# Kernel optimization log

Measured on AMD Instinct MI355X. Metric: run time of the kernel, lower is better.

The kernel has to match this reference:

```python
import math
import jax
import jax.numpy as jnp
from jax import lax
import numpy as np

D_MODEL = 1024
BATCH = 16
SEQ = 2048
DEPTH = 2

GRID_W = 64
CTX_LEN = 256
Q_BLOCK = 128
ROPE_THETA = 10000.0
EPS = 1e-6
N_MOD = 9

HEAD_DIM = 64
GROUP_WIDTH = D_MODEL // 4
N_HEADS_A = GROUP_WIDTH // HEAD_DIM
N_KV_A = N_HEADS_A // 2
GQA_GROUP = N_HEADS_A // N_KV_A
N_HEADS_C = GROUP_WIDTH // HEAD_DIM
DIFF_DIM = HEAD_DIM // 2
DIFF_VDIM = HEAD_DIM
GMLP_GROUPS = GROUP_WIDTH // HEAD_DIM
GMLP_GROUP_DIM = HEAD_DIM
GMLP_WIDTH = GROUP_WIDTH
CHUNK = 128
CONV_CH = GROUP_WIDTH
CONV_K = 31
D_FF = ((8 * D_MODEL // 3 + 127) // 128) * 128

IN_SPLITS = (
    N_HEADS_A * HEAD_DIM,
    N_HEADS_C * 2 * DIFF_DIM,
    N_KV_A * HEAD_DIM,
    N_KV_A * HEAD_DIM,
    N_HEADS_C * 2 * DIFF_DIM,
    N_HEADS_C * DIFF_VDIM,
    2 * GMLP_WIDTH,
    2 * CONV_CH,
)
IN_COLS = sum(IN_SPLITS)
KV_LO = IN_SPLITS[0] + IN_SPLITS[1]
KV_HI = KV_LO + sum(IN_SPLITS[2:6])


def rms_norm(x, g):
    x32 = x.astype(jnp.float32)
    y = x32 * lax.rsqrt(jnp.mean(x32 * x32, axis=-1, keepdims=True) + EPS)
    return y.astype(x.dtype) * g


def split_cols(x, sizes):
    return jnp.split(x, np.cumsum(sizes)[:-1].tolist(), axis=-1)


def adaln(cvec, w, b):
    m = jax.nn.silu(cvec) @ w + b
    return m.reshape(m.shape[:-1] + (N_MOD, 1, D_MODEL))


def modulate(h, g, mod, i):
    return rms_norm(h, g) * (1 + mod[..., i + 1, :, :]) + mod[..., i, :, :]


def swiglu(x, w_in, w_out):
    a, b = jnp.split(x @ w_in, 2, axis=-1)
    return (jax.nn.silu(a) * b) @ w_out


def axial_rope_tables(row, col, head_dim):
    quarter = head_dim // 4
    inv = ROPE_THETA ** (-jnp.arange(quarter, dtype=jnp.float32) / quarter)
    ang = jnp.concatenate([row.astype(jnp.float32)[:, None] * inv,
                           col.astype(jnp.float32)[:, None] * inv], axis=-1)
    return jnp.cos(ang), jnp.sin(ang)


def apply_rope(x, cos, sin):
    x1, x2 = jnp.split(x, 2, axis=-1)
    cos = cos.astype(x.dtype)
    sin = sin.astype(x.dtype)
    return jnp.concatenate([x1 * cos - x2 * sin, x1 * sin + x2 * cos], axis=-1)


def sweep_query_blocks(fn, q):
    n, d = q.shape[-2], q.shape[-1]
    qb = jnp.moveaxis(q.reshape(q.shape[:-2] + (n // Q_BLOCK, Q_BLOCK, d)), -3, 0)
    out = jnp.moveaxis(lax.map(fn, qb), 0, -3)
    return out.reshape(out.shape[:-3] + (n, out.shape[-1]))


def to_heads(x, n_heads, d):
    b, n, _ = x.shape
    return x.reshape(b, n, n_heads, d).transpose(0, 2, 1, 3)


def gqa_q_heads(q, g):
    b, n, _ = q.shape
    q = rms_norm(q.reshape(b, n, N_KV_A, GQA_GROUP, HEAD_DIM), g)
    return q.transpose(0, 2, 3, 1, 4)


def gqa_attend(q, k, v):
    s = jnp.einsum('bkgqd,bksd->bkgqs', q, k) * HEAD_DIM ** -0.5
    p = jax.nn.softmax(s.astype(jnp.float32), axis=-1).astype(v.dtype)
    return jnp.einsum('bkgqs,bksd->bkgqd', p, v)


def merge_gqa(o):
    b, kv, g, n, d = o.shape
    return o.transpose(0, 3, 1, 2, 4).reshape(b, n, kv * g * d)


def diff_qk_heads(x):
    b, n, _ = x.shape
    return x.reshape(b, n, N_HEADS_C, 2, DIFF_DIM).transpose(0, 2, 3, 1, 4)


def diff_lambda(lp, lam_init):
    lp = lp.astype(jnp.float32)
    return jnp.exp(jnp.sum(lp[0] * lp[1])) - jnp.exp(jnp.sum(lp[2] * lp[3])) + lam_init


def diff_attend(q, k, v, lam):
    s = jnp.einsum('bhcqd,bhcsd->bhcqs', q, k) * DIFF_DIM ** -0.5
    p = jax.nn.softmax(s.astype(jnp.float32), axis=-1)
    a = (p[:, :, 0] - lam * p[:, :, 1]).astype(v.dtype)
    return jnp.einsum('bhqs,bhsd->bhqd', a, v)


def diff_finish(o, g_sub, lam_init):
    o = rms_norm(o, g_sub) * (1.0 - lam_init)
    b, h, n, d = o.shape
    return o.transpose(0, 2, 1, 3).reshape(b, n, h * d)


def chunk_gmlp(uv, g_v, w_s, b_s):
    u, v = jnp.split(jax.nn.gelu(uv), 2, axis=-1)
    v = rms_norm(v, g_v)
    b, n, _ = v.shape
    vb = v.reshape(b, n // CHUNK, CHUNK, GMLP_GROUPS, GMLP_GROUP_DIM)
    mixed = jnp.einsum('gpq,bcqgd->bcpgd', w_s, vb) + jnp.transpose(b_s)[:, :, None]
    return u * mixed.reshape(b, n, GMLP_WIDTH)


def conformer_conv(glu_in, w_dw, b_dw, g_n):
    a, gate = jnp.split(glu_in, 2, axis=-1)
    y = a * jax.nn.sigmoid(gate)
    y = lax.conv_general_dilated(
        y, w_dw[:, None, :], window_strides=(1,), padding=[(CONV_K // 2, CONV_K // 2)],
        dimension_numbers=('NWC', 'WIO', 'NWC'), feature_group_count=CONV_CH) + b_dw
    return jax.nn.silu(rms_norm(y, g_n))


def setup_inputs(seed: int = 0) -> dict:
    key = jax.random.key(seed)
    ks = jax.random.split(key, 24)
    f32 = jnp.float32

    def nrm(k, shape, scale):
        return jax.random.normal(k, shape, f32) * scale

    return {
        "x": nrm(ks[0], (BATCH, SEQ, D_MODEL), 1.0),
        "c": nrm(ks[1], (BATCH, D_MODEL), 1.0),
        "ctx": nrm(ks[2], (BATCH, CTX_LEN, D_MODEL), 1.0),
        "c_ctx": nrm(ks[3], (D_MODEL,), 1.0),
        "w_ada": nrm(ks[4], (DEPTH, D_MODEL, N_MOD * D_MODEL), 0.5 * D_MODEL ** -0.5),
        "b_ada": nrm(ks[5], (DEPTH, N_MOD * D_MODEL), 0.02),
        "g_norm": 1.0 + nrm(ks[6], (DEPTH, 3, D_MODEL), 0.02),
        "w_ff1_in": nrm(ks[7], (DEPTH, D_MODEL, 2 * D_FF), D_MODEL ** -0.5),
        "w_ff1_out": nrm(ks[8], (DEPTH, D_FF, D_MODEL), D_FF ** -0.5),
        "w_ff2_in": nrm(ks[9], (DEPTH, D_MODEL, 2 * D_FF), D_MODEL ** -0.5),
        "w_ff2_out": nrm(ks[10], (DEPTH, D_FF, D_MODEL), D_FF ** -0.5),
        "w_in": nrm(ks[11], (DEPTH, D_MODEL, IN_COLS), D_MODEL ** -0.5),
        "w_out": nrm(ks[12], (DEPTH, D_MODEL, D_MODEL), D_MODEL ** -0.5),
        "g_q_a": 1.0 + nrm(ks[13], (DEPTH, HEAD_DIM), 0.02),
        "g_k_a": 1.0 + nrm(ks[14], (DEPTH, HEAD_DIM), 0.02),
        "lam_c": nrm(ks[15], (DEPTH, 4, DIFF_DIM), 0.1),
        "g_sub_c": 1.0 + nrm(ks[16], (DEPTH, DIFF_VDIM), 0.02),
        "g_v_b": 1.0 + nrm(ks[17], (DEPTH, GMLP_WIDTH), 0.02),
        "w_s_b": nrm(ks[18], (DEPTH, GMLP_GROUPS, CHUNK, CHUNK), CHUNK ** -0.5),
        "b_s_b": 1.0 + nrm(ks[19], (DEPTH, GMLP_GROUPS, CHUNK), 0.02),
        "w_dw_d": nrm(ks[20], (DEPTH, CONV_K, CONV_CH), CONV_K ** -0.5),
        "b_dw_d": nrm(ks[21], (DEPTH, CONV_CH), 0.02),
        "g_conv_d": 1.0 + nrm(ks[22], (DEPTH, CONV_CH), 0.02),
        "g_final": 1.0 + nrm(ks[23], (D_MODEL,), 0.02),
    }


def reference(x, c, ctx, c_ctx, w_ada, b_ada, g_norm, w_ff1_in, w_ff1_out, w_ff2_in,
              w_ff2_out, w_in, w_out, g_q_a, g_k_a, lam_c, g_sub_c, g_v_b, w_s_b, b_s_b,
              w_dw_d, b_dw_d, g_conv_d, g_final):
    n = x.shape[1]
    rows = n // GRID_W
    row = jnp.repeat(jnp.arange(rows, dtype=jnp.int32), GRID_W)
    col = jnp.tile(jnp.arange(GRID_W, dtype=jnp.int32), rows)
    cos_a, sin_a = axial_rope_tables(row, col, HEAD_DIM)
    cos_c, sin_c = axial_rope_tables(row, col, DIFF_DIM)

    h, hc = x, ctx
    for l in range(DEPTH):
        last = l == DEPTH - 1
        m = adaln(c, w_ada[l], b_ada[l])
        mc = adaln(c_ctx, w_ada[l], b_ada[l])

        h = h + 0.5 * m[..., 2, :, :] * swiglu(modulate(h, g_norm[l, 0], m, 0), w_ff1_in[l], w_ff1_out[l])
        hc = hc + 0.5 * mc[..., 2, :, :] * swiglu(modulate(hc, g_norm[l, 0], mc, 0), w_ff1_in[l], w_ff1_out[l])

        hn = modulate(h, g_norm[l, 1], m, 3)
        hcn = modulate(hc, g_norm[l, 1], mc, 3)
        qa, qc, ka, va, kc, vc, uv, glu = split_cols(hn @ w_in[l], IN_SPLITS)
        if last:
            ka_x, va_x, kc_x, vc_x = split_cols(hcn @ w_in[l, :, KV_LO:KV_HI], IN_SPLITS[2:6])
        else:
            qa_x, qc_x, ka_x, va_x, kc_x, vc_x, uv_x, glu_x = split_cols(hcn @ w_in[l], IN_SPLITS)
        ka_x = rms_norm(to_heads(ka_x, N_KV_A, HEAD_DIM), g_k_a[l])
        va_x = to_heads(va_x, N_KV_A, HEAD_DIM)
        kc_x = diff_qk_heads(kc_x)
        vc_x = to_heads(vc_x, N_HEADS_C, DIFF_VDIM)
        lam_init = 0.8 - 0.6 * math.exp(-0.3 * l)
        lam = diff_lambda(lam_c[l], lam_init)

        qa_h = apply_rope(gqa_q_heads(qa, g_q_a[l]), cos_a, sin_a)
        ka_all = jnp.concatenate(
            [apply_rope(rms_norm(to_heads(ka, N_KV_A, HEAD_DIM), g_k_a[l]), cos_a, sin_a), ka_x], axis=2)
        va_all = jnp.concatenate([to_heads(va, N_KV_A, HEAD_DIM), va_x], axis=2)
        oa = merge_gqa(sweep_query_blocks(lambda qb: gqa_attend(qb, ka_all, va_all), qa_h))

        qc_h = apply_rope(diff_qk_heads(qc), cos_c, sin_c)
        kc_all = jnp.concatenate([apply_rope(diff_qk_heads(kc), cos_c, sin_c), kc_x], axis=3)
        vc_all = jnp.concatenate([to_heads(vc, N_HEADS_C, DIFF_VDIM), vc_x], axis=2)
        oc = diff_finish(sweep_query_blocks(lambda qb: diff_attend(qb, kc_all, vc_all, lam), qc_h),
                         g_sub_c[l], lam_init)

        ob = chunk_gmlp(uv, g_v_b[l], w_s_b[l], b_s_b[l])
        od = conformer_conv(glu, w_dw_d[l], b_dw_d[l], g_conv_d[l])

        mix = jnp.concatenate([oa, oc, ob, od], axis=-1) @ w_out[l]
        h = h + m[..., 5, :, :] * mix

        if not last:
            oa_x = merge_gqa(gqa_attend(gqa_q_heads(qa_x, g_q_a[l]), ka_x, va_x))
            oc_x = diff_finish(diff_attend(diff_qk_heads(qc_x), kc_x, vc_x, lam), g_sub_c[l], lam_init)
            ob_x = chunk_gmlp(uv_x, g_v_b[l], w_s_b[l], b_s_b[l])
            od_x = conformer_conv(glu_x, w_dw_d[l], b_dw_d[l], g_conv_d[l])
            mix_x = jnp.concatenate([oa_x, oc_x, ob_x, od_x], axis=-1) @ w_out[l]
            hc = hc + mc[..., 5, :, :] * mix_x

        h = h + 0.5 * m[..., 8, :, :] * swiglu(modulate(h, g_norm[l, 2], m, 6), w_ff2_in[l], w_ff2_out[l])
        if not last:
            hc = hc + 0.5 * mc[..., 8, :, :] * swiglu(modulate(hc, g_norm[l, 2], mc, 6), w_ff2_in[l], w_ff2_out[l])

    return rms_norm(h, g_final)
```

## Files before the change

### kernel.hip

```cpp
#include <hip/hip_runtime.h>
#include <hip/hip_cooperative_groups.h>
#include <cstdint>
#include <cstdio>
#include <cmath>
namespace cg = cooperative_groups;

#ifndef N_LAUNCH_MODE
#define N_LAUNCH_MODE 1
#endif

typedef unsigned short bf16_t;
typedef short bf16x8 __attribute__((ext_vector_type(8)));
typedef short s16x4 __attribute__((ext_vector_type(4)));
typedef float f32x4 __attribute__((ext_vector_type(4)));
typedef float f32x2 __attribute__((ext_vector_type(2)));
typedef float f32x16 __attribute__((ext_vector_type(16)));
typedef unsigned u32x2 __attribute__((ext_vector_type(2)));
typedef unsigned u32x4 __attribute__((ext_vector_type(4)));
typedef __bf16 bf2_t __attribute__((ext_vector_type(2)));
#define DI __device__ __forceinline__

constexpr int D = 1024, NB = 16, SEQ = 2048, CTX = 256, NLAT = NB * SEQ, NCTX = NB * CTX, NTOK = NLAT + NCTX;
constexpr int DFF = 2816, INC = 2304, KEYS = SEQ + CTX, DEPTH = 2, MODW = 9 * D;
constexpr int NTHR = 512;
// ... 105 lines not shown
#pragma unroll
                for (int r = 0; r < 17; ++r) acc[r] += s[r * 1024 + ks * 128 + k] * wv;
            }
#pragma unroll
            for (int r = 0; r < 17; ++r) red[(ks * 17 + r) * 64 + col] = acc[r];
            __syncthreads();
            for (int i = t; i < 17 * 64; i += NTHR) {
                const int r = i >> 6, cc = i & 63; float sum = 0.f;
#pragma unroll
                for (int q = 0; q < 8; ++q) sum += red[(q * 17 + r) * 64 + cc];
                p.mods[((size_t)l * 17 + r) * MODW + col0 + cc] = sum + p.b_ada[(size_t)l * MODW + col0 + cc];
            }
            __syncthreads();
        } else {
            const int e = (u - U_TR - U_WS - U_ADA) * 512 + t;
            const int pos = e / 48, j = e % 48, row = pos >> 6, col = pos & 63;
            float ang; float* dst;
            if (j < 32) { const float inv = exp2f(-(float)(j & 15) * (13.287712379549449f / 16.f)); ang = (float)(j < 16 ? row : col) * inv; dst = p.ropeA + ((size_t)pos * 32 + j) * 2; }
            else { const int jj = j - 32; const float inv = exp2f(-(float)(jj & 7) * (13.287712379549449f / 8.f)); ang = (float)(jj < 8 ? row : col) * inv; dst = p.ropeC + ((size_t)pos * 16 + jj) * 2; }
            double sn, cs; sincos_d((double)ang, sn, cs);
            dst[0] = (float)cs; dst[1] = (float)sn;
        }
    }
}

template <bool FINAL>
DI void phase_norm(const Params& p, const float* lat, const float* cx, const float* g, const float* mods_l, int mi, int nrows) {
    const int wid = TID() >> 6, lane = TID() & 63;
    for (int u = blockIdx.x; u < nrows / 8; u += gridDim.x) {
        const int row = u * 8 + wid;
        const float* src = row < NLAT ? lat + (size_t)row * D : cx + (size_t)(row - NLAT) * D;
        const int mb = row < NLAT ? row / SEQ : 16;
        f32x4 v[4]; float ss = 0.f;
#pragma unroll
        for (int i = 0; i < 4; ++i) { v[i] = *(const f32x4*)(src + i * 256 + lane * 4); ss += v[i][0] * v[i][0] + v[i][1] * v[i][1] + v[i][2] * v[i][2] + v[i][3] * v[i][3]; }
        ss = wave_sum(ss);
        const float rstd = rsqrtf(ss * (1.f / D) + EPS);
        if (FINAL) {
#pragma unroll
            for (int i = 0; i < 4; ++i) { const int col = i * 256 + lane * 4; const f32x4 gv = *(const f32x4*)(g + col); *(f32x4*)(p.out + (size_t)row * D + col) = v[i] * rstd * gv; }
        } else {
            const float* sh = mods_l + (size_t)mb * MODW + mi * D; const float* scl = sh + D;
#pragma unroll
            for (int i = 0; i < 4; ++i) {
                const int col = i * 256 + lane * 4;
                const f32x4 gv = *(const f32x4*)(g + col), sv = *(const f32x4*)(scl + col), bv = *(const f32x4*)(sh + col);
                const f32x4 o = v[i] * rstd * gv * (1.f + sv) + bv;
                u32x2 w; w[0] = pk2(o[0], o[1]); w[1] = pk2(o[2], o[3]);
                *(u32x2*)(p.xn + (size_t)row * D + col) = w;
            }
        }
    }
}

constexpr int BM = 256, BK = 64, HALF = 128, HT = HALF * BK, NXCD = 8, WGM = 8;
DI int lds_byte(int r, int c) { const int st = (r >> 4) * 2 + (c >> 5), rr = r & 15, cc = c & 31, ob = rr * 64 + cc * 2; return st * 1024 + (ob ^ (((ob >> 9) & 1) << 5)); }
DI void stage_rc(int b, int& R, int& C) { const int st = b / 1024, sb = b % 1024, swz = sb ^ (((sb >> 9) & 1) << 5); R = (st >> 1) * 16 + swz / 64; C = (st & 1) * 32 + (swz % 64) / 2; }

#define LAS __attribute__((address_space(3)))
constexpr int HTB = HALF * BK * 2;
DI void gemm_tile(const bf16_t* A, const bf16_t* Bt, int K, int brow, int bcol, f32x4 (&acc)[2][2][4][2], LAS unsigned char* lds) {
    const int tid = TID(), wid = __builtin_amdgcn_readfirstlane(tid >> 6), lane = tid & 63, wr = wid >> 2, wc = wid & 3, fr = lane & 15, fq = lane >> 4;
    const int nt = K / BK;
    unsigned voff[2];
#pragma unroll
    for (int i = 0; i < 2; ++i) { int R, C; stage_rc(tid * 16 + i * 8192, R, C); voff[i] = (unsigned)(R * K + C) * 2u; }
    const size_t kstep = (size_t)(BK * 2), hstep = (size_t)HALF * K * 2;
    const unsigned ldsw = (unsigned)wid * 1024u;
    const int aoff = lds_byte(wr * 64 + fr, fq * 8), boff = lds_byte(wc * 32 + fr, fq * 8);
#define SA(b, h) (((b) * 2 + (h)) * HTB)
#define SB(b, h) ((4 + (b) * 2 + (h)) * HTB)
#define STAGE(bufoff, gbase) do { _Pragma("unroll") for (int _i = 0; _i < 2; ++_i) \
        __builtin_amdgcn_global_load_lds((const unsigned*)((const char*)(gbase) + voff[_i]), (LAS unsigned*)(lds + (bufoff) + ldsw + _i * 8192), 16, 0, 0); } while (0)
#define LDA(dst, b, h) do { _Pragma("unroll") for (int m = 0; m < 4; ++m) _Pragma("unroll") for (int k = 0; k < 2; ++k) dst[m][k] = *(const LAS bf16x8*)(lds + SA(b, h) + aoff + m * 2048 + k * 1024); } while (0)
#define LDB(dst, b, h) do { _Pragma("unroll") for (int n = 0; n < 2; ++n) _Pragma("unroll") for (int k = 0; k < 2; ++k) dst[n][k] = *(const LAS bf16x8*)(lds + SB(b, h) + boff + n * 2048 + k * 1024); } while (0)
#define MMA(ai, bj, At_, Bt_) do { __builtin_amdgcn_s_setprio(1); _Pragma("unroll") for (int m = 0; m < 4; ++m) _Pragma("unroll") for (int n = 0; n < 2; ++n) _Pragma("unroll") for (int k = 0; k < 2; ++k) \
        acc[ai][bj][m][n] = __builtin_amdgcn_mfma_f32_16x16x32_bf16(Bt_[n][k], At_[m][k], acc[ai][bj][m][n], 0, 0, 0); __builtin_amdgcn_s_setprio(0); } while (0)
#define WAIT_V(n) asm volatile("s_waitcnt vmcnt(" #n ")" ::: "memory")
#define WAIT_L(n) asm volatile("s_waitcnt lgkmcnt(" #n ")" ::: "memory")
#define BAR __builtin_amdgcn_s_barrier()
#define SCHED __builtin_amdgcn_sched_barrier(0)
#pragma unroll
    for (int a = 0; a < 2; ++a)
#pragma unroll
        for (int b = 0; b < 2; ++b)
#pragma unroll
            for (int m = 0; m < 4; ++m)
#pragma unroll
                for (int n = 0; n < 2; ++n) acc[a][b][m][n] = (f32x4){0.f, 0.f, 0.f, 0.f};
    bf16x8 At[4][2], B0[2][2], B1[2][2];
    const char* cA = (const char*)A + (size_t)brow * K * 2; const char* cB = (const char*)Bt + (size_t)bcol * K * 2;
    STAGE(SB(0, 0), cB); STAGE(SA(0, 0), cA); STAGE(SB(0, 1), cB + hstep); STAGE(SA(0, 1), cA + hstep);
    if (wr == 1) BAR;
    WAIT_V(4); BAR;
    STAGE(SB(1, 0), cB + kstep); STAGE(SA(1, 0), cA + kstep); STAGE(SB(1, 1), cB + hstep + kstep);
    WAIT_V(6); BAR;
    for (int t = 0; t < nt - 2; t += 2) {
        const char* a1 = cA + (size_t)(t + 1) * kstep; const char* a2 = cA + (size_t)(t + 2) * kstep; const char* b2 = cB + (size_t)(t + 2) * kstep;
        const char* a3 = a2 + kstep; const char* b3 = b2 + kstep;
        LDB(B0, 0, 0); SCHED; LDA(At, 0, 0); STAGE(SA(1, 1), a1 + hstep);
        WAIT_L(8); BAR; WAIT_L(0); MMA(0, 0, At, B0); BAR; SCHED;
        LDB(B1, 0, 1); STAGE(SB(0, 0), b2);
        BAR; WAIT_L(0); MMA(0, 1, At, B1); BAR;
        LDA(At, 0, 1); STAGE(SA(0, 0), a2);
        BAR; WAIT_L(0); MMA(1, 0, At, B0); BAR; SCHED;
        STAGE(SB(0, 1), b2 + hstep);
        WAIT_V(6); BAR; MMA(1, 1, At, B1); BAR;
        LDB(B0, 1, 0); SCHED; LDA(At, 1, 0); STAGE(SA(0, 1), a2 + hstep);
        WAIT_L(8); BAR; WAIT_L(0); MMA(0, 0, At, B0); BAR; SCHED;
        LDB(B1, 1, 1); STAGE(SB(1, 0), b3);
        BAR; WAIT_L(0); MMA(0, 1, At, B1); BAR;
        LDA(At, 1, 1); STAGE(SA(1, 0), a3);
        BAR; WAIT_L(0); MMA(1, 0, At, B0); BAR; SCHED;
        STAGE(SB(1, 1), b3 + hstep);
        WAIT_V(6); BAR; MMA(1, 1, At, B1); BAR;
    }
    { LDB(B0, 0, 0); LDA(At, 0, 0); STAGE(SA(1, 1), cA + (size_t)(nt - 1) * kstep + hstep);
      BAR; WAIT_L(0); MMA(0, 0, At, B0); BAR;
      LDB(B1, 0, 1); BAR; WAIT_L(0); MMA(0, 1, At, B1); BAR;
      LDA(At, 0, 1); WAIT_V(4); BAR; WAIT_L(0); MMA(1, 0, At, B0); MMA(1, 1, At, B1); BAR; }
    { LDB(B0, 1, 0); LDA(At, 1, 0); WAIT_V(2); BAR; WAIT_L(0); MMA(0, 0, At, B0); BAR;
      LDB(B1, 1, 1); WAIT_V(0); BAR; WAIT_L(0); MMA(0, 1, At, B1); BAR;
      LDA(At, 1, 1); BAR; WAIT_L(0); MMA(1, 0, At, B0); MMA(1, 1, At, B1); BAR; }
    if (wr == 0) BAR;
}

DI void tile_order(int L, int nM, int nN, int& pm, int& pn) {
    const int nwg = nM * nN; int wgid = L;
    { const int q = nwg / NXCD, r = nwg % NXCD, xcd = wgid % NXCD, off = wgid / NXCD; wgid = (xcd < r ? xcd * (q + 1) : r * (q + 1) + (xcd - r) * q) + off; }
    const int nig = WGM * nN, gid = wgid / nig, fm = gid * WGM, gsz = (nM - fm) < WGM ? (nM - fm) : WGM;
    pm = fm + ((wgid % nig) % gsz); pn = (wgid % nig) / gsz;
}

struct EpiSwiglu {
    bf16_t* hid;
    DI void operator()(f32x4 (&acc)[2][2][4][2], int pm, int pn, char* smem) const {
        const int wid = TID() >> 6, lane = TID() & 63, wr = wid >> 2, wc = wid & 3, fr = lane & 15, fq = lane >> 4;
#pragma unroll
        for (int ai = 0; ai < 2; ++ai)
#pragma unroll
            for (int m = 0; m < 4; ++m) {
                const int row = pm * BM + ai * HALF + wr * 64 + m * 16 + fr;
#pragma unroll
                for (int n = 0; n < 2; ++n) {
                    const f32x4 a = acc[ai][0][m][n], b = acc[ai][1][m][n];
                    u32x2 w; w[0] = pk2(silu_f(a[0]) * b[0], silu_f(a[1]) * b[1]); w[1] = pk2(silu_f(a[2]) * b[2], silu_f(a[3]) * b[3]);
                    *(u32x2*)(hid + (size_t)row * DFF + pn * 128 + wc * 32 + n * 16 + fq * 4) = w;
                }
            }
    }
};
struct EpiResid {
    const float *lat_in, *cx_in; float *lat_out, *cx_out; const float* gate; float gs;
    DI void operator()(f32x4 (&acc)[2][2][4][2], int pm, int pn, char* smem) const {
        const int wid = TID() >> 6, lane = TID() & 63, wr = wid >> 2, wc = wid & 3, fr = lane & 15, fq = lane >> 4;
        const int row0 = pm * BM; const bool islat = row0 < NLAT;
        const size_t base = (size_t)(islat ? row0 : row0 - NLAT) * D + (size_t)(wr * 64 + fr) * D + pn * BM + wc * 32 + fq * 4;
        const float* in = (islat ? lat_in : cx_in) + base;
        float* out = (islat ? lat_out : cx_out) + base;
        const float* gt = gate + (size_t)(islat ? row0 / SEQ : 16) * MODW + pn * BM + wc * 32 + fq * 4;
        f32x4 gv[2][2];
#pragma unroll
        for (int bj = 0; bj < 2; ++bj)
#pragma unroll
            for (int n = 0; n < 2; ++n) gv[bj][n] = *(const f32x4*)(gt + bj * HALF + n * 16) * gs;
#pragma unroll
        for (int ai = 0; ai < 2; ++ai)
#pragma unroll
            for (int m = 0; m < 4; ++m) {
                const size_t ro = (size_t)(ai * HALF + m * 16) * D;
                f32x4 hv[2][2];
#pragma unroll
                for (int bj = 0; bj < 2; ++bj)
#pragma unroll
                    for (int n = 0; n < 2; ++n) hv[bj][n] = *(const f32x4*)(in + ro + bj * HALF + n * 16);
#pragma unroll
                for (int bj = 0; bj < 2; ++bj)
#pragma unroll
                    for (int n = 0; n < 2; ++n) *(f32x4*)(out + ro + bj * HALF + n * 16) = hv[bj][n] + gv[bj][n] * acc[ai][bj][m][n];
                if (m & 1) __builtin_amdgcn_sched_barrier(0);
            }
    }
};
constexpr int TS = 257;
struct EpiProj {
    const Params* pp; int l;
    DI void operator()(f32x4 (&acc)[2][2][4][2], int pm, int pn, char* smem) const {
        const Params& p = *pp;
        float* T = (float*)smem;
        const int tid = TID(), wid = tid >> 6, lane = tid & 63, wr = wid >> 2, wc = wid & 3, fr = lane & 15, fq = lane >> 4;
#pragma unroll
        for (int ai = 0; ai < 2; ++ai) {
            __syncthreads();
#pragma unroll
            for (int bj = 0; bj < 2; ++bj)
#pragma unroll
                for (int m = 0; m < 4; ++m)
#pragma unroll
                    for (int n = 0; n < 2; ++n)
#pragma unroll
                        for (int j = 0; j < 4; ++j) T[(wr * 64 + m * 16 + fr) * TS + bj * HALF + wc * 32 + n * 16 + fq * 4 + j] = acc[ai][bj][m][n][j];
            __syncthreads();
            const int rl = tid & 127, seg = tid >> 7, grow = pm * BM + ai * HALF + rl;
            const bool islat = grow < NLAT;
            const int b = islat ? grow / SEQ : (grow - NLAT) / CTX;
            const int pos = islat ? grow % SEQ : SEQ + (grow - NLAT) % CTX;
            const float* xr = T + rl * TS + seg * 64;
            if (pn == 0 || (pn == 2 && seg < 2)) {
                const float* g = (pn == 0 ? p.g_q_a : p.g_k_a) + l * 64;
                bf16_t* dst = pn == 0 ? p.QA + ((size_t)(b * 4 + seg) * KEYS + pos) * 64 : p.KA + ((size_t)(b * 2 + seg) * KEYS + pos) * 64;
                float ss = 0.f;
                for (int i = 0; i < 64; ++i) ss += xr[i] * xr[i];
                const float rstd = rsqrtf(ss * (1.f / 64.f) + EPS);
                const float* rp = p.ropeA + (size_t)(islat ? pos : 0) * 64;
                for (int i0 = 0; i0 < 32; i0 += 8) {
                    float o1[8], o2[8];
#pragma unroll
                    for (int i = 0; i < 8; ++i) {
                        const float a = xr[i0 + i] * rstd * g[i0 + i], bb = xr[i0 + i + 32] * rstd * g[i0 + i + 32];
                        float cs = 1.f, sn = 0.f;
                        if (islat) { cs = rp[(i0 + i) * 2]; sn = rp[(i0 + i) * 2 + 1]; }
                        o1[i] = a * cs - bb * sn; o2[i] = a * sn + bb * cs;
                    }
                    u32x4 w1, w2;
#pragma unroll
                    for (int i = 0; i < 4; ++i) { w1[i] = pk2(o1[2 * i], o1[2 * i + 1]); w2[i] = pk2(o2[2 * i], o2[2 * i + 1]); }
                    *(u32x4*)(dst + i0) = w1; *(u32x4*)(dst + 32 + i0) = w2;
                }
            } else if (pn == 1 || pn == 3) {
                bf16_t* base = (pn == 1 ? p.QC : p.KC);
                const float* rp = p.ropeC + (size_t)(islat ? pos : 0) * 32;
#pragma unroll
                for (int mp = 0; mp < 2; ++mp) {
                    bf16_t* dst = base + ((size_t)((b * 4 + seg) * 2 + mp) * KEYS + pos) * 32;
                    for (int i0 = 0; i0 < 16; i0 += 8) {
                        float o1[8], o2[8];
#pragma unroll
                        for (int i = 0; i < 8; ++i) {
                            const float a = xr[mp * 32 + i0 + i], bb = xr[mp * 32 + i0 + i + 16];
                            float cs = 1.f, sn = 0.f;
                            if (islat) { cs = rp[(i0 + i) * 2]; sn = rp[(i0 + i) * 2 + 1]; }
                            o1[i] = a * cs - bb * sn; o2[i] = a * sn + bb * cs;
                        }
                        u32x4 w1, w2;
#pragma unroll
                        for (int i = 0; i < 4; ++i) { w1[i] = pk2(o1[2 * i], o1[2 * i + 1]); w2[i] = pk2(o2[2 * i], o2[2 * i + 1]); }
                        *(u32x4*)(dst + i0) = w1; *(u32x4*)(dst + 16 + i0) = w2;
                    }
                }
            } else if (pn == 2 || pn == 4) {
                bf16_t* dst = pn == 2 ? p.VtA + ((size_t)(b * 2 + (seg - 2)) * 64) * KEYS + pos : p.VtC + ((size_t)(b * 4 + seg) * 64) * KEYS + pos;
                for (int d = 0; d < 64; ++d) dst[(size_t)d * KEYS] = f2bf(xr[d]);
            } else if (pn == 5) {
                bf16_t* dst = p.U + (size_t)grow * 256 + seg * 64;
                for (int i0 = 0; i0 < 64; i0 += 8) {
                    u32x4 w;
#pragma unroll
                    for (int i = 0; i < 4; ++i) w[i] = pk2(gelu_f(xr[i0 + 2 * i]), gelu_f(xr[i0 + 2 * i + 1]));
                    *(u32x4*)(dst + i0) = w;
                }
            } else if (pn == 6) {
                const float* xrow = T + rl * TS; float ss = 0.f;
                for (int i = 0; i < 256; ++i) { const float gv = gelu_f(xrow[i]); ss += gv * gv; }
                const float rstd = rsqrtf(ss * (1.f / 256.f) + EPS);
                const float* g = p.g_v_b + l * 256 + seg * 64;
                bf16_t* dst = p.VN + (size_t)grow * 256 + seg * 64;
                for (int i0 = 0; i0 < 64; i0 += 8) {
                    u32x4 w;
#pragma unroll
                    for (int i = 0; i < 4; ++i) w[i] = pk2(gelu_f(xr[i0 + 2 * i]) * rstd * g[i0 + 2 * i], gelu_f(xr[i0 + 2 * i + 1]) * rstd * g[i0 + 2 * i + 1]);
                    *(u32x4*)(dst + i0) = w;
                }
            } else {
                if (seg < 2) {
                    const float* gr = xr + 128;
                    bf16_t* dst = p.Y + (size_t)grow * 256 + (pn - 7) * 128 + seg * 64;
                    for (int i0 = 0; i0 < 64; i0 += 8) {
                        u32x4 w;
#pragma unroll
                        for (int i = 0; i < 4; ++i) w[i] = pk2(xr[i0 + 2 * i] * sigmoid_f(gr[i0 + 2 * i]), xr[i0 + 2 * i + 1] * sigmoid_f(gr[i0 + 2 * i + 1]));
                        *(u32x4*)(dst + i0) = w;
                    }
                }
            }
        }
        __syncthreads();
    }
};

template <class Epi>
DI void phase_gemm(const bf16_t* A, const bf16_t* Bt, int M, int N, int K, const Epi& epi, char* smem) {
    const int nM = M / BM, nN = N / BM, nwg = nM * nN;
    for (int L = blockIdx.x; L < nwg; L += gridDim.x) {
        int pm, pn; tile_order(L, nM, nN, pm, pn);
        f32x4 acc[2][2][4][2];
        gemm_tile(A, Bt, K, pm * BM, pn * BM, acc, (LAS unsigned char*)smem);
        epi(acc, pm, pn, smem);
    }
}

constexpr int VROW = 144;
template <int DQK>
DI void attn_core(const bf16_t* Q, const bf16_t* Kg, const bf16_t* Vt, int qpos0, int key_lo, int nkt, float sc, f32x16 (&O)[2], char* smem) {
    constexpr int KROW = DQK * 2 + 16, KBUF = 64 * KROW, VBUF = 64 * VROW, NKS = DQK / 16;
    char* kb_[2] = {smem, smem + KBUF};
    char* vb_[2] = {smem + 2 * KBUF, smem + 2 * KBUF + VBUF};
    const int tid = TID(), lane = tid & 63, wid = tid >> 6, r = lane & 31, h = lane >> 5;
    bf16x8 qf[NKS];
#pragma unroll
    for (int ks = 0; ks < NKS; ++ks) qf[ks] = *(const bf16x8*)(Q + (size_t)(qpos0 + wid * 32 + r) * DQK + ks * 16 + 8 * h);
#pragma unroll
    for (int i = 0; i < 16; ++i) { O[0][i] = 0.f; O[1][i] = 0.f; }
    float m_run = -1e30f, l_run = 0.f;
    constexpr int KCH = DQK / 8;
    const bool kact = tid < 64 * KCH;
    const int kkey = tid / KCH, kch = tid % KCH, vd = tid >> 3, vch = tid & 7;
    u32x4 kreg = {0, 0, 0, 0}, vreg;
    auto gload = [&](int t) {
        const int key0 = key_lo + t * 64;
        if (kact) kreg = *(const u32x4*)(Kg + (size_t)(key0 + kkey) * DQK + kch * 8);
        vreg = *(const u32x4*)(Vt + (size_t)vd * KEYS + key0 + vch * 8);
    };
    auto lstore = [&](int bsel) {
        if (kact) *(u32x4*)(kb_[bsel] + kkey * KROW + kch * 16) = kreg;
        *(u32x4*)(vb_[bsel] + vd * VROW + vch * 16) = vreg;
    };
    __syncthreads();
    gload(0); lstore(0);
    __syncthreads();
    for (int t = 0; t < nkt; ++t) {
        const int cur = t & 1;
        if (t + 1 < nkt) gload(t + 1);
        const char* kb = kb_[cur]; const char* vb = vb_[cur];
#pragma unroll
        for (int kk = 0; kk < 2; ++kk) {
            f32x16 s;
#pragma unroll
            for (int i = 0; i < 16; ++i) s[i] = 0.f;
#pragma unroll
            for (int ks = 0; ks < NKS; ++ks) {
                const bf16x8 kf = *(const bf16x8*)(kb + (kk * 32 + r) * KROW + ks * 32 + 16 * h);
                s = __builtin_amdgcn_mfma_f32_32x32x16_bf16(kf, qf[ks], s, 0, 0, 0);
            }
            float mx = s[0];
#pragma unroll
            for (int i = 1; i < 16; ++i) mx = fmaxf(mx, s[i]);
            mx = fmaxf(mx, __shfl_xor(mx, 32));
            const float m_new = fmaxf(m_run, mx * sc);
            const float alpha = __builtin_amdgcn_exp2f(m_run - m_new);
            m_run = m_new;
            float ps = 0.f;
#pragma unroll
            for (int i = 0; i < 16; ++i) { s[i] = __builtin_amdgcn_exp2f(s[i] * sc - m_new); ps += s[i]; }
            l_run = l_run * alpha + ps;
#pragma unroll
            for (int i = 0; i < 16; ++i) { O[0][i] *= alpha; O[1][i] *= alpha; }
#pragma unroll
            for (int st = 0; st < 2; ++st) {
                u32x4 pw;
#pragma unroll
                for (int i = 0; i < 4; ++i) pw[i] = pk2(s[8 * st + 2 * i], s[8 * st + 2 * i + 1]);
                const bf16x8 pf = __builtin_bit_cast(bf16x8, pw);
#pragma unroll
                for (int dt = 0; dt < 2; ++dt) {
                    const char* vp = vb + (dt * 32 + r) * VROW + (kk * 32 + 16 * st + 4 * h) * 2;
                    const u32x2 lo = *(const u32x2*)vp, hi = *(const u32x2*)(vp + 16);
                    u32x4 vw = {lo[0], lo[1], hi[0], hi[1]};
                    O[dt] = __builtin_amdgcn_mfma_f32_32x32x16_bf16(__builtin_bit_cast(bf16x8, vw), pf, O[dt], 0, 0, 0);
                }
            }
        }
        if (t + 1 < nkt) lstore(cur ^ 1);
        __syncthreads();
    }
    const float lt = l_run + __shfl_xor(l_run, 32);
    const float inv = 1.f / lt;
#pragma unroll
    for (int i = 0; i < 16; ++i) { O[0][i] *= inv; O[1][i] *= inv; }
}

DI void store_OT(const f32x16 (&O)[2], bf16_t* dst  , int h) {
#pragma unroll
    for (int dt = 0; dt < 2; ++dt)
#pragma unroll
        for (int gq = 0; gq < 4; ++gq) {
            u32x2 w; w[0] = pk2(O[dt][4 * gq], O[dt][4 * gq + 1]); w[1] = pk2(O[dt][4 * gq + 2], O[dt][4 * gq + 3]);
            *(u32x2*)(dst + dt * 32 + 8 * gq + 4 * h) = w;
        }
}

DI void attn_unit(const Params& p, int l, int uidx, bool isC, int nqb, char* smem) {
    const int qb = uidx % nqb, bh = uidx / nqb, head = bh & 3, b = bh >> 2;
    const int lane = TID() & 63, wid = TID() >> 6, r = lane & 31, h = lane >> 5;
    const int qpos0 = qb < 8 ? qb * 256 : SEQ, key_lo = qb < 8 ? 0 : SEQ, nkt = qb < 8 ? KEYS / 64 : CTX / 64;
    const int qpos = qpos0 + wid * 32 + r;
    const size_t grow = qpos < SEQ ? (size_t)b * SEQ + qpos : (size_t)NLAT + b * CTX + (qpos - SEQ);
    if (!isC) {
        f32x16 O[2];
        attn_core<64>(p.QA + (size_t)(b * 4 + head) * KEYS * 64, p.KA + (size_t)(b * 2 + (head >> 1)) * KEYS * 64, p.VtA + (size_t)(b * 2 + (head >> 1)) * 64 * KEYS,
                      qpos0, key_lo, nkt, 0.125f * 1.4426950408889634f, O, smem);
        store_OT(O, p.cat + grow * D + head * 64, h);
    } else {
        const float lam_init = 0.8f - 0.6f * __expf(-0.3f * (float)l);
        float d0 = 0.f, d1 = 0.f;
        const float* lp = p.lam_c + l * 128;
        for (int i = 0; i < 32; ++i) { d0 += lp[i] * lp[32 + i]; d1 += lp[64 + i] * lp[96 + i]; }
        const float lam = __expf(d0) - __expf(d1) + lam_init;
        const bf16_t* Vt = p.VtC + (size_t)(b * 4 + head) * 64 * KEYS;
        f32x16 O0[2], O1[2];
        attn_core<32>(p.QC + (size_t)((b * 4 + head) * 2 + 0) * KEYS * 32, p.KC + (size_t)((b * 4 + head) * 2 + 0) * KEYS * 32, Vt, qpos0, key_lo, nkt,
                      0.17677669529663687f * 1.4426950408889634f, O0, smem);
        attn_core<32>(p.QC + (size_t)((b * 4 + head) * 2 + 1) * KEYS * 32, p.KC + (size_t)((b * 4 + head) * 2 + 1) * KEYS * 32, Vt, qpos0, key_lo, nkt,
                      0.17677669529663687f * 1.4426950408889634f, O1, smem);
        float ss = 0.f;
#pragma unroll
        for (int dt = 0; dt < 2; ++dt)
#pragma unroll
            for (int i = 0; i < 16; ++i) { const float v = O0[dt][i] - lam * O1[dt][i]; O0[dt][i] = v; ss += v * v; }
        ss += __shfl_xor(ss, 32);
        const float rstd = rsqrtf(ss * (1.f / 64.f) + EPS) * (1.f - lam_init);
        const float* g = p.g_sub_c + l * 64;
#pragma unroll
        for (int dt = 0; dt < 2; ++dt)
#pragma unroll
            for (int i = 0; i < 16; ++i) O0[dt][i] *= rstd * g[dt * 32 + 8 * (i >> 2) + 4 * h + (i & 3)];
        store_OT(O0, p.cat + grow * D + 256 + head * 64, h);
    }
}

DI void gmlp_unit(const Params& p, int l, int uidx, char* smem) {
    const int g = uidx & 3, c = uidx >> 2, tid = TID(), lane = tid & 63, wid = tid >> 6, fr = lane & 15, fq = lane >> 4;
    bf16_t* vT = (bf16_t*)smem;
    constexpr int VS = 136;
    __syncthreads();
    {
        const int q = tid >> 2, d0 = (tid & 3) * 16;
        const bf16_t* src = p.VN + (size_t)(c * 128 + q) * 256 + g * 64 + d0;
        const bf16x8 a = *(const bf16x8*)src, bb = *(const bf16x8*)(src + 8);
#pragma unroll
        for (int j = 0; j < 8; ++j) { vT[(d0 + j) * VS + q] = (bf16_t)a[j]; vT[(d0 + 8 + j) * VS + q] = (bf16_t)bb[j]; }
    }
    __syncthreads();
    f32x4 acc[4];
#pragma unroll
    for (int n = 0; n < 4; ++n) acc[n] = (f32x4){0.f, 0.f, 0.f, 0.f};
    const bf16_t* wrow = p.Ws + ((size_t)(l * 4 + g) * 128 + wid * 16 + fr) * 128;
#pragma unroll
    for (int ks = 0; ks < 4; ++ks) {
        const bf16x8 af = *(const bf16x8*)(wrow + ks * 32 + fq * 8);
#pragma unroll
        for (int n = 0; n < 4; ++n) {
            const bf16x8 bfv = *(const bf16x8*)(vT + (n * 16 + fr) * VS + ks * 32 + fq * 8);
            acc[n] = __builtin_amdgcn_mfma_f32_16x16x32_bf16(bfv, af, acc[n], 0, 0, 0);
        }
    }
    const int prow = wid * 16 + fr; const size_t grow = (size_t)c * 128 + prow;
    const float bias = p.b_s_b[(l * 4 + g) * 128 + prow];
#pragma unroll
    for (int n = 0; n < 4; ++n) {
        const int col = g * 64 + n * 16 + fq * 4;
        const u32x2 uu = *(const u32x2*)(p.U + grow * 256 + col);
        u32x2 w;
        w[0] = pk2(bflo(uu[0]) * (acc[n][0] + bias), bfhi(uu[0]) * (acc[n][1] + bias));
        w[1] = pk2(bflo(uu[1]) * (acc[n][2] + bias), bfhi(uu[1]) * (acc[n][3] + bias));
        *(u32x2*)(p.cat + grow * D + 512 + col) = w;
    }
}

DI void conv_unit(const Params& p, int l, int uidx, char* smem) {
    const int tid = TID(), lane = tid & 63, wid = tid >> 6;
    bf16_t* yin = (bf16_t*)smem;
    float* co = (float*)(smem + 94 * 256 * 2);
    const int row0 = uidx * 64;
    int s0, s1;
    if (row0 < NLAT) { s0 = (row0 / SEQ) * SEQ; s1 = s0 + SEQ; } else { s0 = NLAT + ((row0 - NLAT) / CTX) * CTX; s1 = s0 + CTX; }
    __syncthreads();
    for (int i = tid; i < 94 * 32; i += NTHR) {
        const int rr = i >> 5, ch8 = (i & 31) * 8, gr = row0 - 15 + rr;
        u32x4 v = {0, 0, 0, 0};
        if (gr >= s0 && gr < s1) v = *(const u32x4*)(p.Y + (size_t)gr * 256 + ch8);
        *(u32x4*)(yin + rr * 256 + ch8) = v;
    }
    __syncthreads();
    {
        const int ch = tid & 255, th = tid >> 8;
        float w[31];
#pragma unroll
        for (int k = 0; k < 31; ++k) w[k] = p.w_dw_d[(size_t)(l * 31 + k) * 256 + ch];
        const float bias = p.b_dw_d[l * 256 + ch];
        for (int i = th * 32; i < th * 32 + 32; ++i) {
            float a = bias;
#pragma unroll
            for (int k = 0; k < 31; ++k) a += w[k] * bf2f(yin[(i + k) * 256 + ch]);
            co[i * 256 + ch] = a;
        }
    }
    __syncthreads();
#pragma unroll
    for (int j = 0; j < 8; ++j) {
        const int tk = wid * 8 + j;
        const f32x4 v = *(const f32x4*)(co + tk * 256 + lane * 4);
        const float ss = wave_sum(v[0] * v[0] + v[1] * v[1] + v[2] * v[2] + v[3] * v[3]);
        const float rstd = rsqrtf(ss * (1.f / 256.f) + EPS);
        const f32x4 g = *(const f32x4*)(p.g_conv_d + l * 256 + lane * 4);
        u32x2 w; w[0] = pk2(silu_f(v[0] * rstd * g[0]), silu_f(v[1] * rstd * g[1])); w[1] = pk2(silu_f(v[2] * rstd * g[2]), silu_f(v[3] * rstd * g[3]));
        *(u32x2*)(p.cat + (size_t)(row0 + tk) * D + 768 + lane * 4) = w;
    }
}

DI void phase_mixers(const Params& p, int l, bool withctx, char* smem) {
    const int nqb = withctx ? 9 : 8;
    const int nC = NB * 4 * nqb, nA = nC, nG = (withctx ? NTOK : NLAT) / 128 * 4, nV = (withctx ? NTOK : NLAT) / 64;
    const int total = nC + nA + nG + nV;
    for (int u = blockIdx.x; u < total; u += gridDim.x) {
        asm volatile("" : "+s"(l));
        if (u < nC) attn_unit(p, l, u, true, nqb, smem);
        else if (u < nC + nA) attn_unit(p, l, u - nC, false, nqb, smem);
        else if (u < nC + nA + nG) gmlp_unit(p, l, u - nC - nA, smem);
        else conv_unit(p, l, u - nC - nA - nG, smem);
    }
}

#define XB_TMO      128
#define XB_XCNT(j)  (256  + 64 * (j))
#define XB_XSUB(j)  (1280 + 64 * (j))
#define XB_XGEN(j)  (2304 + 64 * (j))
#define XB_TOP      3328
#define XB_TOPGEN   3392
#define XCD_BAR_WORDS 3456
#define XB_SPIN_CAP (1u << 22)
DI unsigned xb_ld(unsigned* p) { return __hip_atomic_load(p, __ATOMIC_RELAXED, __HIP_MEMORY_SCOPE_AGENT); }
DI unsigned xb_add(unsigned* p, unsigned v) { return __hip_atomic_fetch_add(p, v, __ATOMIC_RELAXED, __HIP_MEMORY_SCOPE_AGENT); }
DI unsigned xb_xcc_id() { return (unsigned)__builtin_amdgcn_s_getreg((3 << 11) | 20) & 0xFu; }
#define XB_SPIN(cond, bar) do { unsigned _sp = 0; while (cond) { __builtin_amdgcn_s_sleep(1); \
    if ((++_sp & 255u) == 0u) { if (xb_ld(&(bar)[XB_TMO])) break; if (_sp > XB_SPIN_CAP) { atomicAdd(&(bar)[XB_TMO], 1u); break; } } } } while (0)
DI void xcd_barrier_complete(unsigned* bar, unsigned x, unsigned& nloc, unsigned& nx) {
    const unsigned G = gridDim.x;
    unsigned sum, cnt, mine, sp = 0u;
    for (;;) {
        sum = 0u; cnt = 0u; mine = 0u;
#pragma unroll
        for (unsigned j = 0; j < 16; ++j) { const unsigned c = xb_ld(&bar[XB_XCNT(j)]); sum += c; cnt += (c > 0u) ? 1u : 0u; mine = (j == x) ? c : mine; }
        if (sum == G) break;
        __builtin_amdgcn_s_sleep(1);
        if ((++sp & 255u) == 0u) { if (xb_ld(&bar[XB_TMO])) break; if (sp > XB_SPIN_CAP) { atomicAdd(&bar[XB_TMO], 1u); break; } }
    }
    nloc = mine > 0u ? mine : 1u; nx = cnt > 0u ? cnt : 1u;
}
DI void xcd_barrier(unsigned* bar, volatile LAS unsigned* st) {
    asm volatile("s_waitcnt vmcnt(0)" ::: "memory");
    __syncthreads();
    if (__builtin_amdgcn_workitem_id_x() == 0) {
        __builtin_amdgcn_s_waitcnt(0);
        const unsigned x = xb_xcc_id();
        unsigned nloc = st[0], nx = st[1];
        if (nloc == 0u) { xcd_barrier_complete(bar, x, nloc, nx); st[0] = nloc; st[1] = nx; }
        const unsigned old = xb_add(&bar[XB_XSUB(x)], 1u);
        const unsigned gen = old / nloc;
        if (old + 1u == (gen + 1u) * nloc) {
            __builtin_amdgcn_fence(__ATOMIC_RELEASE, "agent");
            asm volatile("s_waitcnt vmcnt(0)" ::: "memory");
            const unsigned og = xb_add(&bar[XB_TOP], 1u);
            const unsigned tg = og / nx;
            if (og + 1u == (tg + 1u) * nx) xb_add(&bar[XB_TOPGEN], 1u);
            else XB_SPIN(xb_ld(&bar[XB_TOPGEN]) == tg, bar);
            __builtin_amdgcn_fence(__ATOMIC_ACQUIRE, "agent");
            xb_add(&bar[XB_XGEN(x)], 1u);
            asm volatile("s_waitcnt vmcnt(0)" ::: "memory");
        } else {
            XB_SPIN(xb_ld(&bar[XB_XGEN(x)]) == gen, bar);
            __builtin_amdgcn_fence(__ATOMIC_ACQUIRE, "agent");
            asm volatile("s_waitcnt vmcnt(0)" ::: "memory");
        }
    }
    __syncthreads();
}

constexpr int PH_PER_LAYER = 10, N_PHASES = 1 + DEPTH * PH_PER_LAYER + 1;

typedef const __attribute__((address_space(4))) Params* KParamsPtr;
__global__ void __launch_bounds__(NTHR) mega(Params p_unused, int ph_lo, int ph_hi) {
    extern __shared__ __attribute__((aligned(16))) char smem[];
    volatile LAS unsigned* xst = (volatile LAS unsigned*)(smem + LDS_BYTES - 16);
    if (ph_hi - ph_lo > 1) {
        if (__builtin_amdgcn_workitem_id_x() == 0) {
            xst[0] = 0u; xst[1] = 0u;
            KParamsPtr kp0 = (KParamsPtr)__builtin_amdgcn_kernarg_segment_ptr();
            (void)xb_add(&kp0->bar[XB_XCNT(xb_xcc_id())], 1u);
        }
        __syncthreads();
    }
#ifndef PROBE_PH
#define PROBE_PH -1
#endif
    for (int it = ph_lo; it < ph_hi + (PROBE_PH >= 0 ? 1 : 0); ++it) {
        const int ph = (PROBE_PH >= 0 && it > PROBE_PH) ? it - 1 : it;
        if (it == ph_lo + 1) cg::this_grid().sync();
        else if (it > ph_lo) { KParamsPtr kpb = (KParamsPtr)__builtin_amdgcn_kernarg_segment_ptr(); asm volatile("" : "+s"(kpb)); xcd_barrier(kpb->bar, xst); }
        KParamsPtr kp = (KParamsPtr)__builtin_amdgcn_kernarg_segment_ptr();
        asm volatile("" : "+s"(kp));
        const Params& p = *(const Params*)kp;
        if (ph == 0) { phase_prologue(p, smem); continue; }
        if (ph == N_PHASES - 1) { phase_norm<true>(p, p.out, p.hc, p.g_final, nullptr, 0, NLAT); continue; }
        const int l = (ph - 1) / PH_PER_LAYER, s = (ph - 1) % PH_PER_LAYER;
        const bool last = l == DEPTH - 1;
        const float* mods_l = p.mods + (size_t)l * 17 * MODW;
        const bool first = (l == 0 && s <= 2);
        const float* lat_in = first ? p.x : p.out;
        const float* cx_in = first ? p.ctx : p.hc;
        if (s == 0 || s == 3 || s == 7) {
            const int j = s == 0 ? 0 : (s == 3 ? 1 : 2);
            phase_norm<false>(p, lat_in, cx_in, p.g_norm + (l * 3 + j) * D, mods_l, 3 * j, (s == 7 && last) ? NLAT : NTOK);
        } else if (s == 1 || s == 8) {
            EpiSwiglu e{p.hid};
            phase_gemm(p.xn, (s == 1 ? p.Wff1in : p.Wff2in) + (size_t)l * D * 2 * DFF, (s == 8 && last) ? NLAT : NTOK, 2 * DFF, D, e, smem);
        } else if (s == 2 || s == 6 || s == 9) {
            const bf16_t* A = s == 6 ? p.cat : p.hid;
            const bf16_t* Bt = s == 2 ? p.Wff1out + (size_t)l * D * DFF : (s == 9 ? p.Wff2out + (size_t)l * D * DFF : p.Wout + (size_t)l * D * D);
            const int K = s == 6 ? D : DFF, gi = s == 2 ? 2 : (s == 6 ? 5 : 8);
            EpiResid e{lat_in, cx_in, p.out, p.hc, mods_l + gi * D, s == 6 ? 1.0f : 0.5f};
            phase_gemm(A, Bt, (s != 2 && last) ? NLAT : NTOK, D, K, e, smem);
        } else if (s == 4) {
            EpiProj e{&p, l}; phase_gemm(p.xn, p.Win + (size_t)l * D * INC, NTOK, INC, D, e, smem);
        } else {
            phase_mixers(p, l, !last, smem);
        }
    }
}

extern "C" void kernel_launch(void* const* d_in, const int* in_sizes, int n_in, void* d_out, int out_size, void* d_ws, size_t ws_size, hipStream_t stream) {
    static int grid = 0;
    if (grid == 0) {
        int dev = 0, cus = 0, per_cu = 0;
        hipGetDevice(&dev);
        hipDeviceGetAttribute(&cus, hipDeviceAttributeMultiprocessorCount, dev);
        if (hipFuncSetAttribute((const void*)mega, hipFuncAttributeMaxDynamicSharedMemorySize, LDS_BYTES) != hipSuccess) fprintf(stderr, "hipFuncSetAttribute failed\n");
        if (hipOccupancyMaxActiveBlocksPerMultiprocessor(&per_cu, (const void*)mega, NTHR, LDS_BYTES) != hipSuccess || per_cu < 1) { fprintf(stderr, "occupancy query: %d\n", per_cu); per_cu = 1; }
        (void)hipGetLastError();
        grid = cus * per_cu;
        fprintf(stderr, "grid = %d (cus %d per_cu %d) ws_size %zu\n", grid, cus, per_cu, ws_size);
    }
    Params p{};
    const float** pin = (const float**)&p;
    for (int i = 0; i < 24; ++i) pin[i] = (const float*)d_in[i];
    p.out = (float*)d_out;
    char* w = (char*)d_ws; size_t off = 0;
    auto take = [&](size_t bytes) { char* r = w + off; off += (bytes + 255) & ~(size_t)255; return r; };
    p.Wff1in = (bf16_t*)take((size_t)DEPTH * D * 2 * DFF * 2);
    p.Wff1out = (bf16_t*)take((size_t)DEPTH * D * DFF * 2);
    p.Wff2in = (bf16_t*)take((size_t)DEPTH * D * 2 * DFF * 2);
    p.Wff2out = (bf16_t*)take((size_t)DEPTH * D * DFF * 2);
    p.Win = (bf16_t*)take((size_t)DEPTH * D * INC * 2);
    p.Wout = (bf16_t*)take((size_t)DEPTH * D * D * 2);
    p.Ws = (bf16_t*)take((size_t)DEPTH * 4 * 128 * 128 * 2);
    p.mods = (float*)take((size_t)DEPTH * 17 * MODW * 4);
    p.ropeA = (float*)take((size_t)SEQ * 32 * 2 * 4);
    p.ropeC = (float*)take((size_t)SEQ * 16 * 2 * 4);
    p.bar = (unsigned*)take((size_t)XCD_BAR_WORDS * 4);
    p.hc = (float*)take((size_t)NCTX * D * 4);
    p.xn = (bf16_t*)take((size_t)NTOK * D * 2);
    p.cat = p.xn;
    p.hid = (bf16_t*)take((size_t)NTOK * DFF * 2);
    {
        char* q = (char*)p.hid; size_t o2 = 0;
        auto take2 = [&](size_t bytes) { char* r = q + o2; o2 += (bytes + 255) & ~(size_t)255; return r; };
        p.QA = (bf16_t*)take2((size_t)NB * 4 * KEYS * 64 * 2);
        p.KA = (bf16_t*)take2((size_t)NB * 2 * KEYS * 64 * 2);
        p.VtA = (bf16_t*)take2((size_t)NB * 2 * 64 * KEYS * 2);
        p.QC = (bf16_t*)take2((size_t)NB * 4 * 2 * KEYS * 32 * 2);
        p.KC = (bf16_t*)take2((size_t)NB * 4 * 2 * KEYS * 32 * 2);
        p.VtC = (bf16_t*)take2((size_t)NB * 4 * 64 * KEYS * 2);
        p.U = (bf16_t*)take2((size_t)NTOK * 256 * 2);
        p.VN = (bf16_t*)take2((size_t)NTOK * 256 * 2);
        p.Y = (bf16_t*)take2((size_t)NTOK * 256 * 2);
    }
    if (off > ws_size) { fprintf(stderr, "workspace too small: need %zu have %zu\n", off, ws_size); return; }
#if N_LAUNCH_MODE == 1
    if (hipMemsetAsync(p.bar, 0, (size_t)XCD_BAR_WORDS * 4, stream) != hipSuccess) fprintf(stderr, "memset of barrier words failed\n");
    int lo = 0, hi = N_PHASES;
    void* args[] = {&p, &lo, &hi};
    hipError_t e = hipLaunchCooperativeKernel((const void*)mega, dim3(grid), dim3(NTHR), args, LDS_BYTES, stream);
    if (e != hipSuccess) fprintf(stderr, "cooperative launch failed: %s (grid %d)\n", hipGetErrorString(e), grid);
#else
    for (int ph = 0; ph < N_PHASES; ++ph) hipLaunchKernelGGL(mega, dim3(grid), dim3(NTHR), LDS_BYTES, stream, p, ph, ph + 1);
#endif
}
```

Measured before the change: 5.297 ms.

## Software-pipeline attention core with 4-slot LDS ring and reorder mixer work units

Rewrites the flash-attention inner loop to use a 4-slot shared-memory ring with loads issued three tiles ahead, and prefetches K/V fragments into registers so the next QK MFMA overlaps the current softmax and PV. The online-softmax rescale is skipped when no lane's running max increases. The mixer work list now puts all long latent attention units first and the short context-query units after them, so long units start earliest. This uses more LDS and registers, which may reduce occupancy or change the sched_barrier interleaving.

```diff
diff --git a/kernel.hip b/kernel.hip
--- a/kernel.hip
+++ b/kernel.hip
@@ -431,9 +431,8 @@
 constexpr int VROW = 144;
 template <int DQK>
 DI void attn_core(const bf16_t* Q, const bf16_t* Kg, const bf16_t* Vt, int qpos0, int key_lo, int nkt, float sc, f32x16 (&O)[2], char* smem) {
-    constexpr int KROW = DQK * 2 + 16, KBUF = 64 * KROW, VBUF = 64 * VROW, NKS = DQK / 16;
-    char* kb_[2] = {smem, smem + KBUF};
-    char* vb_[2] = {smem + 2 * KBUF, smem + 2 * KBUF + VBUF};
+    constexpr int KROW = DQK * 2 + 16, KBUF = 64 * KROW, VBUF = 64 * VROW, NKS = DQK / 16, NSLOT = 4;
+    LAS char* lds = (LAS char*)smem;
     const int tid = TID(), lane = tid & 63, wid = tid >> 6, r = lane & 31, h = lane >> 5;
     bf16x8 qf[NKS];
 #pragma unroll
@@ -444,62 +443,90 @@
     constexpr int KCH = DQK / 8;
     const bool kact = tid < 64 * KCH;
     const int kkey = tid / KCH, kch = tid % KCH, vd = tid >> 3, vch = tid & 7;
+    const int kst = kkey * KROW + kch * 16, vst = NSLOT * KBUF + vd * VROW + vch * 16;
+    const int krd = r * KROW + 16 * h, vrd = NSLOT * KBUF + r * VROW + 8 * h;
+    const bf16_t* kg = Kg + (size_t)(key_lo + kkey) * DQK + kch * 8;
+    const bf16_t* vg = Vt + (size_t)vd * KEYS + key_lo + vch * 8;
     u32x4 kreg = {0, 0, 0, 0}, vreg;
-    auto gload = [&](int t) {
-        const int key0 = key_lo + t * 64;
-        if (kact) kreg = *(const u32x4*)(Kg + (size_t)(key0 + kkey) * DQK + kch * 8);
-        vreg = *(const u32x4*)(Vt + (size_t)vd * KEYS + key0 + vch * 8);
+    bf16x8 kf[NKS]; u32x2 vf[2][2][2];
+    auto gload = [&](int t) { if (kact) kreg = *(const u32x4*)(kg + (size_t)t * 64 * DQK); vreg = *(const u32x4*)(vg + t * 64); };
+    auto lstore = [&](int slot) { if (kact) *(LAS u32x4*)(lds + slot * KBUF + kst) = kreg; *(LAS u32x4*)(lds + slot * VBUF + vst) = vreg; };
+    auto ldk = [&](int slot, int kk) {
+        const LAS char* kb = lds + slot * KBUF + krd + kk * 32 * KROW;
+#pragma unroll
+        for (int ks = 0; ks < NKS; ++ks) kf[ks] = *(const LAS bf16x8*)(kb + ks * 32);
     };
-    auto lstore = [&](int bsel) {
-        if (kact) *(u32x4*)(kb_[bsel] + kkey * KROW + kch * 16) = kreg;
-        *(u32x4*)(vb_[bsel] + vd * VROW + vch * 16) = vreg;
+    auto ldv = [&](int slot, int kk) {
+        const LAS char* vb = lds + slot * VBUF + vrd + kk * 64;
+#pragma unroll
+        for (int st = 0; st < 2; ++st)
+#pragma unroll
+            for (int dt = 0; dt < 2; ++dt) { const LAS char* vp = vb + dt * 32 * VROW + st * 32; vf[st][dt][0] = *(const LAS u32x2*)vp; vf[st][dt][1] = *(const LAS u32x2*)(vp + 16); }
     };
+    auto qk = [&]() -> f32x16 {
+        f32x16 s;
+#pragma unroll
+        for (int i = 0; i < 16; ++i) s[i] = 0.f;
+#pragma unroll
+        for (int ks = 0; ks < NKS; ++ks) s = __builtin_amdgcn_mfma_f32_32x32x16_bf16(kf[ks], qf[ks], s, 0, 0, 0);
+        return s;
+    };
+    auto soft_pv = [&](f32x16& s) {
+        float mx = s[0];
+#pragma unroll
+        for (int i = 1; i < 16; ++i) mx = __ocml_fmax_f32(mx, s[i]);
+        mx = fmaxf(mx, __shfl_xor(mx, 32));
+        const float m_new = fmaxf(m_run, mx * sc);
+        if (__builtin_amdgcn_ballot_w64(m_new > m_run) != 0ull) {
+            const float alpha = __builtin_amdgcn_exp2f(m_run - m_new);
+            m_run = m_new; l_run *= alpha;
+#pragma unroll
+            for (int i = 0; i < 16; ++i) { O[0][i] *= alpha; O[1][i] *= alpha; }
+        }
+        float ps = 0.f;
+#pragma unroll
+        for (int i = 0; i < 16; ++i) { s[i] = __builtin_amdgcn_exp2f(s[i] * sc - m_run); ps += s[i]; }
+        l_run += ps;
+#pragma unroll
+        for (int st = 0; st < 2; ++st) {
+            u32x4 pw;
+#pragma unroll
+            for (int i = 0; i < 4; ++i) pw[i] = pk2(s[8 * st + 2 * i], s[8 * st + 2 * i + 1]);
+            const bf16x8 pf = __builtin_bit_cast(bf16x8, pw);
+#pragma unroll
+            for (int dt = 0; dt < 2; ++dt) {
+                u32x4 vw = {vf[st][dt][0][0], vf[st][dt][0][1], vf[st][dt][1][0], vf[st][dt][1][1]};
+                O[dt] = __builtin_amdgcn_mfma_f32_32x32x16_bf16(__builtin_bit_cast(bf16x8, vw), pf, O[dt], 0, 0, 0);
+            }
+        }
+    };
     __syncthreads();
     gload(0); lstore(0);
-    __syncthreads();
+    if (nkt > 1) { gload(1); lstore(1); }
+    if (nkt > 2) gload(2);
+    __syncthreads();
+    ldk(0, 0);
+    f32x16 sn = qk();
+    ldk(0, 1);
     for (int t = 0; t < nkt; ++t) {
-        const int cur = t & 1;
-        if (t + 1 < nkt) gload(t + 1);
-        const char* kb = kb_[cur]; const char* vb = vb_[cur];
-#pragma unroll
-        for (int kk = 0; kk < 2; ++kk) {
-            f32x16 s;
-#pragma unroll
-            for (int i = 0; i < 16; ++i) s[i] = 0.f;
-#pragma unroll
-            for (int ks = 0; ks < NKS; ++ks) {
-                const bf16x8 kf = *(const bf16x8*)(kb + (kk * 32 + r) * KROW + ks * 32 + 16 * h);
-                s = __builtin_amdgcn_mfma_f32_32x32x16_bf16(kf, qf[ks], s, 0, 0, 0);
-            }
-            float mx = s[0];
-#pragma unroll
-            for (int i = 1; i < 16; ++i) mx = fmaxf(mx, s[i]);
-            mx = fmaxf(mx, __shfl_xor(mx, 32));
-            const float m_new = fmaxf(m_run, mx * sc);
-            const float alpha = __builtin_amdgcn_exp2f(m_run - m_new);
-            m_run = m_new;
-            float ps = 0.f;
-#pragma unroll
-            for (int i = 0; i < 16; ++i) { s[i] = __builtin_amdgcn_exp2f(s[i] * sc - m_new); ps += s[i]; }
-            l_run = l_run * alpha + ps;
-#pragma unroll
-            for (int i = 0; i < 16; ++i) { O[0][i] *= alpha; O[1][i] *= alpha; }
-#pragma unroll
-            for (int st = 0; st < 2; ++st) {
-                u32x4 pw;
-#pragma unroll
-                for (int i = 0; i < 4; ++i) pw[i] = pk2(s[8 * st + 2 * i], s[8 * st + 2 * i + 1]);
-                const bf16x8 pf = __builtin_bit_cast(bf16x8, pw);
-#pragma unroll
-                for (int dt = 0; dt < 2; ++dt) {
-                    const char* vp = vb + (dt * 32 + r) * VROW + (kk * 32 + 16 * st + 4 * h) * 2;
-                    const u32x2 lo = *(const u32x2*)vp, hi = *(const u32x2*)(vp + 16);
-                    u32x4 vw = {lo[0], lo[1], hi[0], hi[1]};
-                    O[dt] = __builtin_amdgcn_mfma_f32_32x32x16_bf16(__builtin_bit_cast(bf16x8, vw), pf, O[dt], 0, 0, 0);
-                }
-            }
-        }
-        if (t + 1 < nkt) lstore(cur ^ 1);
+        const int cur = t & 3, nxt = (t + 1) & 3;
+        if (t + 2 < nkt) lstore((t + 2) & 3);
+        if (t + 3 < nkt) gload(t + 3);
+        f32x16 s = sn;
+        sn = qk();
+        __builtin_amdgcn_sched_barrier(0);
+        if (t + 1 < nkt) ldk(nxt, 0);
+        ldv(cur, 0);
+        __builtin_amdgcn_sched_barrier(0);
+        soft_pv(s);
+        __builtin_amdgcn_sched_barrier(0);
+        s = sn;
+        if (t + 1 < nkt) sn = qk();
+        __builtin_amdgcn_sched_barrier(0);
+        if (t + 1 < nkt) ldk(nxt, 1);
+        ldv(cur, 1);
+        __builtin_amdgcn_sched_barrier(0);
+        soft_pv(s);
         __syncthreads();
     }
     const float lt = l_run + __shfl_xor(l_run, 32);
@@ -518,8 +545,8 @@
         }
 }
 
-DI void attn_unit(const Params& p, int l, int uidx, bool isC, int nqb, char* smem) {
-    const int qb = uidx % nqb, bh = uidx / nqb, head = bh & 3, b = bh >> 2;
+DI void attn_unit(const Params& p, int l, int bh, int qb, bool isC, char* smem) {
+    const int head = bh & 3, b = bh >> 2;
     const int lane = TID() & 63, wid = TID() >> 6, r = lane & 31, h = lane >> 5;
     const int qpos0 = qb < 8 ? qb * 256 : SEQ, key_lo = qb < 8 ? 0 : SEQ, nkt = qb < 8 ? KEYS / 64 : CTX / 64;
     const int qpos = qpos0 + wid * 32 + r;
@@ -638,15 +665,19 @@
 }
 
 DI void phase_mixers(const Params& p, int l, bool withctx, char* smem) {
-    const int nqb = withctx ? 9 : 8;
-    const int nC = NB * 4 * nqb, nA = nC, nG = (withctx ? NTOK : NLAT) / 128 * 4, nV = (withctx ? NTOK : NLAT) / 64;
-    const int total = nC + nA + nG + nV;
+    const int nL = NB * 4 * 8, nX = withctx ? NB * 4 : 0;
+    const int nG = (withctx ? NTOK : NLAT) / 128 * 4, nV = (withctx ? NTOK : NLAT) / 64;
+    const int total = 2 * nL + 2 * nX + nG + nV;
     for (int u = blockIdx.x; u < total; u += gridDim.x) {
         asm volatile("" : "+s"(l));
-        if (u < nC) attn_unit(p, l, u, true, nqb, smem);
-        else if (u < nC + nA) attn_unit(p, l, u - nC, false, nqb, smem);
-        else if (u < nC + nA + nG) gmlp_unit(p, l, u - nC - nA, smem);
-        else conv_unit(p, l, u - nC - nA - nG, smem);
+        int r = u;
+        if (r < 2 * nL + 2 * nX) {
+            int bh, qb; bool isC;
+            if (r < 2 * nL) { isC = r < nL; if (!isC) r -= nL; bh = r >> 3; qb = r & 7; }
+            else { r -= 2 * nL; isC = r < nX; if (!isC) r -= nX; bh = r; qb = 8; }
+            if (isC) attn_unit(p, l, bh, qb, true, smem); else attn_unit(p, l, bh, qb, false, smem);
+        } else if ((r -= 2 * nL + 2 * nX) < nG) gmlp_unit(p, l, r, smem);
+        else conv_unit(p, l, r - nG, smem);
     }
 }
 
```

New measurement: 4.980 ms. -6.0%, faster.
